# Optimization experiments

Hardware: AMD Instinct MI355X
Metric: run time of the kernel (lower is better)

Reference implementation:

```python
"""Hybrid decoder layer with parallel head groups (Hymba-style integration).

Each layer: pre-RMSNorm -> ONE combined input projection whose columns are
partitioned between two head groups that read the same normalised input:
  group A (8 heads): forgetting attention (FoX): causal softmax attention with
      data-dependent cumulative log-forget-gate bias, QK-norm, no rotary.
  group B (8 heads): dilated sliding-window attention (LongNet mixture of
      dilations (128,1),(512,4),(2048,16)), keys gathered by stride, QK-norm +
      partial rotary (first quarter of head dims, theta=500000); the three
      dilation outputs are merged weighted by their softmax denominators.
Per-group output RMSNorm + gain, concatenation over head groups, ONE output
projection, residual add; then pre-RMSNorm SwiGLU FFN, residual add.

Inputs:  x (BATCH, SEQ, D_MODEL) float32 and per-layer parameters stacked on a
leading DEPTH axis.
Output:  (BATCH, SEQ, D_MODEL).
"""
import math
import jax, jax.numpy as jnp
from jax import lax
import numpy as np

D_MODEL = 1024
BATCH = 32
SEQ = 2048
DEPTH = 1

HEAD_DIM = 64
N_HEADS = D_MODEL // HEAD_DIM
N_HEADS_FOX = N_HEADS // 2
N_HEADS_DIL = N_HEADS - N_HEADS_FOX
W_FOX = N_HEADS_FOX * HEAD_DIM
W_DIL = N_HEADS_DIL * HEAD_DIM
DILATION_PAIRS = ((128, 1), (512, 4), (2048, 16))
ROPE_THETA = 500000.0
ROPE_DIM = HEAD_DIM // 4
Q_BLOCK = 128
D_FF = -(-8 * D_MODEL // (3 * 256)) * 256
EPS = 1e-6
NEG = -1e30
IN_SPLITS = (W_FOX, 2 * W_FOX, 3 * W_FOX, 3 * W_FOX + N_HEADS_FOX,
             3 * W_FOX + N_HEADS_FOX + W_DIL, 3 * W_FOX + N_HEADS_FOX + 2 * W_DIL)
IN_COLS = 3 * W_FOX + N_HEADS_FOX + 3 * W_DIL


def rms_norm(x, g):
    xf = x.astype(jnp.float32)
    y = xf * lax.rsqrt(jnp.mean(xf * xf, axis=-1, keepdims=True) + EPS)
    return (y * g.astype(jnp.float32)).astype(x.dtype)


def partial_rope(x, pos):
    half = ROPE_DIM // 2
    inv_freq = jnp.power(jnp.float32(ROPE_THETA),
                         -jnp.arange(half, dtype=jnp.float32) * 2.0 / ROPE_DIM)
    ang = pos.astype(jnp.float32)[:, None] * inv_freq[None, :]
    cos = jnp.cos(ang)[None, :, None, :]
    sin = jnp.sin(ang)[None, :, None, :]
    x1 = x[..., :half]
    x2 = x[..., half:ROPE_DIM]
    return jnp.concatenate([x1 * cos - x2 * sin, x2 * cos + x1 * sin, x[..., ROPE_DIM:]], axis=-1)


def fox_attention(q, k, v, log_f):
    S = q.shape[1]
    c = jnp.transpose(jnp.cumsum(log_f, axis=1), (0, 2, 1))
    scale = HEAD_DIM ** -0.5
    outs = []
    for i in range(S // Q_BLOCK):
        q0, q1 = i * Q_BLOCK, (i + 1) * Q_BLOCK
        s = jnp.einsum('bqhe,bkhe->bhqk', q[:, q0:q1], k[:, :q1]) * scale
        s = s + (c[:, :, q0:q1, None] - c[:, :, None, :q1])
        mask = np.arange(q0, q1)[:, None] >= np.arange(q1)[None, :]
        s = jnp.where(mask[None, None], s, NEG)
        p = jax.nn.softmax(s, axis=-1)
        outs.append(jnp.einsum('bhqk,bkhe->bqhe', p, v[:, :q1]))
    return jnp.concatenate(outs, axis=1)


def dilated_branch(q, k, v, window, dilation):
    B, S, H, D = q.shape
    n = S // dilation
    wk = window // dilation
    pad = min(wk, n)
    bq = math.gcd(Q_BLOCK, n)
    nb = n // bq
    L = bq + pad
    scale = HEAD_DIM ** -0.5
    qs = q.reshape(B, nb, bq, dilation, H, D)
    kp = jnp.pad(k.reshape(B, n, dilation, H, D), ((0, 0), (pad, 0), (0, 0), (0, 0), (0, 0)))
    vp = jnp.pad(v.reshape(B, n, dilation, H, D), ((0, 0), (pad, 0), (0, 0), (0, 0), (0, 0)))
    starts = np.arange(nb) * bq
    idx = starts[:, None] + np.arange(L)[None, :]
    kb = kp[:, idx]
    vb = vp[:, idx]
    s = jnp.einsum('bnirhe,bnjrhe->bnrhij', qs, kb) * scale
    ii = np.arange(bq)[:, None]
    jj = np.arange(L)[None, :]
    dist = ii + pad - jj
    key_pos = starts[:, None, None] + jj[None] - pad
    mask = (dist >= 0)[None] & (dist <= wk)[None] & (key_pos >= 0)
    s = jnp.where(mask[None, :, None, None], s, NEG)
    lse = jax.nn.logsumexp(s, axis=-1)
    p = jnp.exp(s - lse[..., None])
    o = jnp.einsum('bnrhij,bnjrhe->bnirhe', p, vb).reshape(B, S, H, D)
    lse = jnp.transpose(lse, (0, 1, 4, 2, 3)).reshape(B, S, H)
    return o, lse


def dilated_attention(q, k, v):
    outs, lses = [], []
    for window, dilation in DILATION_PAIRS:
        o, l = dilated_branch(q, k, v, window, dilation)
        outs.append(o)
        lses.append(l)
    w = jax.nn.softmax(jnp.stack(lses, axis=0), axis=0)
    return jnp.sum(w[..., None] * jnp.stack(outs, axis=0), axis=0)


def setup_inputs(seed: int = 0) -> dict:
    key = jax.random.key(seed)
    ks = jax.random.split(key, 16)
    f32 = jnp.float32

    def gain(k, shape):
        return jnp.ones(shape, f32) + 0.02 * jax.random.normal(k, shape, f32)

    return {
        "x": jax.random.normal(ks[0], (BATCH, SEQ, D_MODEL), f32),
        "g_mix": gain(ks[1], (DEPTH, D_MODEL)),
        "w_in": jax.random.normal(ks[2], (DEPTH, D_MODEL, IN_COLS), f32) * D_MODEL ** -0.5,
        "b_forget": jax.random.uniform(ks[3], (DEPTH, N_HEADS_FOX), f32, minval=1.0, maxval=4.0),
        "g_q_fox": gain(ks[4], (DEPTH, HEAD_DIM)),
        "g_k_fox": gain(ks[5], (DEPTH, HEAD_DIM)),
        "g_q_dil": gain(ks[6], (DEPTH, HEAD_DIM)),
        "g_k_dil": gain(ks[7], (DEPTH, HEAD_DIM)),
        "g_out_fox": gain(ks[8], (DEPTH, W_FOX)),
        "g_out_dil": gain(ks[9], (DEPTH, W_DIL)),
        "w_out": jax.random.normal(ks[10], (DEPTH, D_MODEL, D_MODEL), f32) * D_MODEL ** -0.5,
        "g_ffn": gain(ks[11], (DEPTH, D_MODEL)),
        "w_gate": jax.random.normal(ks[12], (DEPTH, D_MODEL, D_FF), f32) * D_MODEL ** -0.5,
        "w_up": jax.random.normal(ks[13], (DEPTH, D_MODEL, D_FF), f32) * D_MODEL ** -0.5,
        "w_down": jax.random.normal(ks[14], (DEPTH, D_FF, D_MODEL), f32) * D_FF ** -0.5,
    }


def reference(x, g_mix, w_in, b_forget, g_q_fox, g_k_fox, g_q_dil, g_k_dil,
              g_out_fox, g_out_dil, w_out, g_ffn, w_gate, w_up, w_down):
    B, S, _ = x.shape
    f32 = jnp.float32
    pos = jnp.arange(S)

    def heads(t, n_h):
        return t.reshape(B, S, n_h, HEAD_DIM).astype(f32)

    for l in range(DEPTH):
        h = rms_norm(x, g_mix[l])
        proj = jnp.einsum('bsd,dc->bsc', h, w_in[l])
        qa, ka, va, fa, qd, kd, vd = jnp.split(proj, IN_SPLITS, axis=-1)

        qa = rms_norm(heads(qa, N_HEADS_FOX), g_q_fox[l])
        ka = rms_norm(heads(ka, N_HEADS_FOX), g_k_fox[l])
        va = heads(va, N_HEADS_FOX)
        log_f = jax.nn.log_sigmoid(fa.astype(f32) + b_forget[l].astype(f32))
        o_fox = fox_attention(qa, ka, va, log_f).reshape(B, S, W_FOX)

        qd = partial_rope(rms_norm(heads(qd, N_HEADS_DIL), g_q_dil[l]), pos)
        kd = partial_rope(rms_norm(heads(kd, N_HEADS_DIL), g_k_dil[l]), pos)
        vd = heads(vd, N_HEADS_DIL)
        o_dil = dilated_attention(qd, kd, vd).reshape(B, S, W_DIL)

        o = jnp.concatenate([rms_norm(o_fox, g_out_fox[l]), rms_norm(o_dil, g_out_dil[l])], axis=-1)
        x = x + jnp.einsum('bsc,cd->bsd', o.astype(x.dtype), w_out[l])

        h = rms_norm(x, g_ffn[l])
        a = jnp.einsum('bsd,df->bsf', h, w_gate[l])
        u = jnp.einsum('bsd,df->bsf', h, w_up[l])
        x = x + jnp.einsum('bsf,fd->bsd', jax.nn.silu(a) * u, w_down[l])
    return x
```

## Files before the change

kernel.hip:

```cpp
#include <hip/hip_runtime.h>
#include <hip/hip_cooperative_groups.h>
#include <cstdio>
#include <cstdint>
namespace cg = cooperative_groups;
namespace pg8 {
#define PG8_LAS __attribute__((address_space(3)))
typedef unsigned short bf16_t;
typedef short bf16x8 __attribute__((ext_vector_type(8)));
typedef float f32x4 __attribute__((ext_vector_type(4)));
typedef unsigned u32x4 __attribute__((ext_vector_type(4)));
constexpr int BM = 256, BK = 64, HALF = 128, HTB = HALF * BK * 2  , STAGE_BYTES = 8 * HTB, NXCD = 8, WGM = 8;

__host__ __device__ __forceinline__ int lds_byte(int r, int c) { const int st = (r >> 4) * 2 + (c >> 5), rr = r & 15, cc = c & 31, ob = rr * 64 + cc * 2; return st * 1024 + (ob ^ (((ob >> 9) & 1) << 5)); }
__host__ __device__ __forceinline__ void stage_rc(int b, int& R, int& C) { const int st = b / 1024, sb = b % 1024, swz = sb ^ (((sb >> 9) & 1) << 5); R = (st >> 1) * 16 + swz / 64; C = (st & 1) * 32 + (swz % 64) / 2; }
__host__ __device__ __forceinline__ int perm32(int rho) { const int n = rho >> 4, i = rho & 15; return 8 * (i >> 2) + 4 * n + (i & 3); }

struct Unit { int pm, pn; };
struct Gemm { const bf16_t* A; const bf16_t* Bt; int M, N, K; };

struct StaticOrder {
    int nM, nN, nwg, G, c;
    __host__ __device__ void init(int M, int N, int G_, int c_) { nM = M / BM; nN = N / BM; nwg = nM * nN; G = G_; c = c_; }
    __host__ __device__ bool next(int i, Unit& u) const {
        const long L = (long)i * G + c; if (L >= nwg) return false;
// ... 49 lines not shown
        PG8_STAGE(PG8_SB(0, 0), cB, voffB); PG8_STAGE(PG8_SB(0, 1), cB + hstep, voffB); PG8_STAGE(PG8_SA(0, 0), cA, voffA); PG8_STAGE(PG8_SA(0, 1), cA + hstep, voffA);
        if (wr == 1) PG8_BAR;
        PG8_WAIT_V(2); PG8_BAR;
        PG8_STAGE(PG8_SB(1, 0), cB + kstep, voffB); PG8_STAGE(PG8_SA(1, 0), cA + kstep, voffA); PG8_STAGE(PG8_SB(1, 1), cB + hstep + kstep, voffB);
        PG8_WAIT_V(6); PG8_BAR;
    } else {
        PG8_STAGE(PG8_SB(0, 0), cB, voffB); PG8_STAGE(PG8_SA(0, 0), cA, voffA); PG8_STAGE(PG8_SB(0, 1), cB + hstep, voffB); PG8_STAGE(PG8_SA(0, 1), cA + hstep, voffA);
        if (wr == 1) PG8_BAR;
        PG8_WAIT_V(4); PG8_BAR;
        PG8_STAGE(PG8_SB(1, 0), cB + kstep, voffB); PG8_STAGE(PG8_SA(1, 0), cA + kstep, voffA); PG8_STAGE(PG8_SB(1, 1), cB + hstep + kstep, voffB);
        PG8_WAIT_V(6); PG8_BAR;
    }
    for (;;) {
        const bool has_next = S.next(ui + 1, nxt);
        const char* nA = has_next ? (const char*)g.A + (size_t)nxt.pm * tstep : cA; const char* nB = has_next ? (const char*)g.Bt + (size_t)nxt.pn * tstep : cB;
        for (int t = 0; t < nt; t += 2) {
            const bool last = (t == nt - 2);
            const char* a1 = cA + (size_t)(t + 1) * kstep;
            const char* a2 = last ? nA : cA + (size_t)(t + 2) * kstep; const char* b2 = last ? nB : cB + (size_t)(t + 2) * kstep;
            const char* a3 = a2 + kstep; const char* b3 = b2 + kstep;
            if (last && has_next) S.a_ready(nxt);
            if constexpr (SP2) {
            PG8_LDB(B0, 0, 0); PG8_LDB(B1, 0, 1); PG8_SCHED; PG8_LDA(At, 0, 0); PG8_STAGE(PG8_SA(1, 1), a1 + hstep, voffA);
            PG8_WAIT_V(8); PG8_WAIT_L(0); PG8_BAR; PG8_MMA(0, 0, At, B0); PG8_MMA(0, 1, At, B1); PG8_BAR; PG8_SCHED;
            PG8_LDA(At, 0, 1); PG8_STAGE(PG8_SB(0, 0), b2, voffB); PG8_STAGE(PG8_SB(0, 1), b2 + hstep, voffB); PG8_STAGE(PG8_SA(0, 0), a2, voffA);
            PG8_WAIT_V(8); PG8_WAIT_L(0); PG8_BAR; PG8_MMA(1, 0, At, B0); PG8_MMA(1, 1, At, B1); PG8_BAR; PG8_SCHED;
            PG8_LDB(B0, 1, 0); PG8_LDB(B1, 1, 1); PG8_SCHED; PG8_LDA(At, 1, 0); PG8_STAGE(PG8_SA(0, 1), a2 + hstep, voffA);
            PG8_WAIT_V(8); PG8_WAIT_L(0); PG8_BAR; PG8_MMA(0, 0, At, B0); PG8_MMA(0, 1, At, B1); PG8_BAR; PG8_SCHED;
            PG8_LDA(At, 1, 1); PG8_STAGE(PG8_SB(1, 0), b3, voffB); PG8_STAGE(PG8_SB(1, 1), b3 + hstep, voffB); PG8_STAGE(PG8_SA(1, 0), a3, voffA);
            PG8_WAIT_V(8); PG8_WAIT_L(0); PG8_BAR; PG8_MMA(1, 0, At, B0); PG8_MMA(1, 1, At, B1); PG8_BAR; PG8_SCHED;
            } else {
            PG8_LDB(B0, 0, 0); PG8_SCHED; PG8_LDA(At, 0, 0); PG8_STAGE(PG8_SA(1, 1), a1 + hstep, voffA);
            PG8_WAIT_L(8); PG8_BAR; PG8_WAIT_L(0); PG8_MMA(0, 0, At, B0); PG8_BAR; PG8_SCHED;
            PG8_LDB(B1, 0, 1); PG8_STAGE(PG8_SB(0, 0), b2, voffB);
            PG8_BAR; PG8_WAIT_L(0); PG8_MMA(0, 1, At, B1); PG8_BAR;
            PG8_LDA(At, 0, 1); PG8_STAGE(PG8_SA(0, 0), a2, voffA);
            PG8_BAR; PG8_WAIT_L(0); PG8_MMA(1, 0, At, B0); PG8_BAR; PG8_SCHED;
            PG8_STAGE(PG8_SB(0, 1), b2 + hstep, voffB);
            PG8_WAIT_V(6); PG8_BAR; PG8_MMA(1, 1, At, B1); PG8_BAR;
            PG8_LDB(B0, 1, 0); PG8_SCHED; PG8_LDA(At, 1, 0); PG8_STAGE(PG8_SA(0, 1), a2 + hstep, voffA);
            PG8_WAIT_L(8); PG8_BAR; PG8_WAIT_L(0); PG8_MMA(0, 0, At, B0); PG8_BAR; PG8_SCHED;
            PG8_LDB(B1, 1, 1); PG8_STAGE(PG8_SB(1, 0), b3, voffB);
            PG8_BAR; PG8_WAIT_L(0); PG8_MMA(0, 1, At, B1); PG8_BAR;
            PG8_LDA(At, 1, 1); PG8_STAGE(PG8_SA(1, 0), a3, voffA);
            PG8_BAR; PG8_WAIT_L(0); PG8_MMA(1, 0, At, B0); PG8_BAR; PG8_SCHED;
            PG8_STAGE(PG8_SB(1, 1), b3 + hstep, voffB);
            PG8_WAIT_V(6); PG8_BAR; PG8_MMA(1, 1, At, B1); PG8_BAR;
            }
        }
        if constexpr (ALIGN_EPI) { if (wr == 0) PG8_BAR; }
        if constexpr (!Epi::AFTER_DRAIN) { E(acc, cur, wr, wc, fr, fq); S.done(cur); }
        if (!has_next) break;
#pragma unroll
        for (int a = 0; a < 2; ++a)
#pragma unroll
            for (int b = 0; b < 2; ++b)
#pragma unroll
                for (int m = 0; m < 4; ++m)
#pragma unroll
                    for (int n = 0; n < 2; ++n) acc[a][b][m][n] = (f32x4){0.f, 0.f, 0.f, 0.f};
        cur = nxt; cA = nA; cB = nB; ++ui;
        if constexpr (ALIGN_EPI) { if (wr == 1) PG8_BAR; }
    }
    PG8_WAIT_V(0);
    if constexpr (!ALIGN_EPI) { if (wr == 0) PG8_BAR; }
    PG8_BAR;
    if constexpr (Epi::AFTER_DRAIN) { E.fused(acc, cur, wr, wc, fr, fq, lds, wid, lane); S.done(cur); }
#undef PG8_SA
#undef PG8_SB
#undef PG8_STAGE
#undef PG8_LDA
#undef PG8_LDB
#undef PG8_MMA
#undef PG8_WAIT_V
#undef PG8_WAIT_L
#undef PG8_BAR
#undef PG8_SCHED
}
}

constexpr int BATCH = 32, SEQ = 2048, DM = 1024, MTOK = BATCH * SEQ, NQKV = 3072, FF = 2816, NGU = 2 * FF, INC = 3080;
constexpr float EPS = 1e-6f, LOG2E = 1.4426950408889634f, QSCALE = 0.125f * LOG2E;
constexpr int NTHREADS = 512, NWAVES = 8;
constexpr int LDS_BYTES = 131072 + 256 + 4096 + 256;
constexpr size_t MiB = 1u << 20;
constexpr size_t WS_GTAB = 25 * MiB + 512 * 1024, WS_CTL = 25 * MiB + 768 * 1024, CTL_BYTES = 16384;
constexpr size_t WS_WQKV = 0, WS_WO = 6 * MiB, WS_WGU = 8 * MiB, WS_WD = 19 * MiB, WS_ROPE = 25 * MiB, WS_LOGF = 26 * MiB, WS_C2 = 28 * MiB, WS_SSQ = 30 * MiB, WS_LSE = 34 * MiB;
constexpr size_t WS_QKV = 40 * MiB, WS_XN = 432 * MiB, WS_OF = 560 * MiB, WS_OD = 624 * MiB, WS_ON = WS_XN, WS_X1B = WS_QKV, WS_H = 168 * MiB, WS_END = 816 * MiB;
constexpr size_t OD_STRIDE = (size_t)MTOK * 512;
constexpr size_t HSTRIDE = (size_t)SEQ * 64 + 2048, SECS = (size_t)256 * HSTRIDE;

#define LAS __attribute__((address_space(3)))
typedef pg8::bf16_t bf16_t;
typedef pg8::f32x4 f32x4;
typedef pg8::u32x4 u32x4;
typedef unsigned u32x2 __attribute__((ext_vector_type(2)));
using pg8::cvt_pk_bf16;
__device__ __forceinline__ float bf2f(unsigned short v) { return __uint_as_float((unsigned)v << 16); }
__device__ __forceinline__ float wave_sum(float v) {
#pragma unroll
    for (int o = 1; o < 64; o <<= 1) v += __shfl_xor(v, o);
    return v;
}

__device__ __forceinline__ float xsum16(float x) { auto r = __builtin_amdgcn_permlane16_swap(__float_as_uint(x), __float_as_uint(x), false, false); return __uint_as_float(r[0]) + __uint_as_float(r[1]); }
__device__ __forceinline__ float xsum32(float x) { auto r = __builtin_amdgcn_permlane32_swap(__float_as_uint(x), __float_as_uint(x), false, false); return __uint_as_float(r[0]) + __uint_as_float(r[1]); }

struct Args {
    const float* x; const float* g_mix; const float* w_in; const float* b_forget; const float* g_q_fox; const float* g_k_fox; const float* g_q_dil; const float* g_k_dil;
    const float* g_out_fox; const float* g_out_dil; const float* w_out; const float* g_ffn; const float* w_gate; const float* w_up; const float* w_down;
    float* out; unsigned char* ws; int ph_lo, ph_hi;
};

struct EpiQKV {
    static constexpr bool PERM = true, AFTER_DRAIN = false;
    bf16_t* O; const float* gtab; const float* rope;
    __device__ __forceinline__ void operator()(const f32x4 (&acc)[2][2][4][2], const pg8::Unit& u, int wr, int wc, int fr, int fq) const {
        const int sec = u.pn >> 1;
        const bool isv = (sec == 2) || (sec == 5), isq = (sec == 0) || (sec == 3), dil = sec >= 3;
        const float* g = gtab + sec * 64;
        const size_t hbase = ((size_t)sec * 256 + (u.pn & 1) * 4 + wc) * HSTRIDE + fq * 8;
        const float qs = isq ? QSCALE : 1.f;
        f32x4 gv[2][2];
#pragma unroll
        for (int bj = 0; bj < 2; ++bj)
#pragma unroll
            for (int n = 0; n < 2; ++n) gv[bj][n] = *(const f32x4*)(g + bj * 32 + fq * 8 + n * 4) * qs;
        const bool rotu = dil && !isv;
        const bool rot = rotu && fq < 2;
        const float sgn = (fq == 0) ? -1.f : 1.f;
#pragma unroll
        for (int ai = 0; ai < 2; ++ai) {
            f32x4 cs[4][2][2];
            if (rot) {
#pragma unroll
                for (int m = 0; m < 4; ++m) { const float* rp = rope + (size_t)((u.pm * 256 + ai * 128 + wr * 64 + m * 16 + fr) & (SEQ - 1)) * 16;
#pragma unroll
                    for (int n = 0; n < 2; ++n) { cs[m][n][0] = *(const f32x4*)(rp + n * 8); cs[m][n][1] = *(const f32x4*)(rp + n * 8 + 4); } }
            }
#pragma unroll
            for (int m = 0; m < 4; ++m) {
                const int row = u.pm * 256 + ai * 128 + wr * 64 + m * 16 + fr;
                f32x4 v[2][2];
#pragma unroll
                for (int bj = 0; bj < 2; ++bj)
#pragma unroll
                    for (int n = 0; n < 2; ++n) v[bj][n] = acc[ai][bj][m][n];
                if (!isv) {
                    float ss = 0.f;
#pragma unroll
                    for (int bj = 0; bj < 2; ++bj)
#pragma unroll
                        for (int n = 0; n < 2; ++n) ss += (v[bj][n][0] * v[bj][n][0] + v[bj][n][1] * v[bj][n][1]) + (v[bj][n][2] * v[bj][n][2] + v[bj][n][3] * v[bj][n][3]);
                    ss = xsum32(xsum16(ss));
                    const float rs = __builtin_amdgcn_rsqf(ss * (1.f / 64.f) + EPS);
#pragma unroll
                    for (int bj = 0; bj < 2; ++bj)
#pragma unroll
                        for (int n = 0; n < 2; ++n) v[bj][n] = v[bj][n] * rs * gv[bj][n];
                    if (rotu) {
#pragma unroll
                        for (int n = 0; n < 2; ++n) {
                            f32x4 pr;
#pragma unroll
                            for (int e = 0; e < 4; ++e) { auto r = __builtin_amdgcn_permlane16_swap(__float_as_uint(v[0][n][e]), __float_as_uint(v[0][n][e]), false, false);
                                pr[e] = __uint_as_float((fq & 1) ? r[0] : r[1]); }
                            if (rot) {
// ... 241 lines not shown
    const bf16_t* OF = (const bf16_t*)(A.ws + WS_OF); const bf16_t* OD = (const bf16_t*)(A.ws + WS_OD); const float* LSE = (const float*)(A.ws + WS_LSE); bf16_t* ON = (bf16_t*)(A.ws + WS_ON);
    const int gw = vcu * NWAVES + wave, NGW = G * NWAVES;
    float gf[8], gd[8];
    { const f32x4 a = *(const f32x4*)(A.g_out_fox + 8 * lane), b = *(const f32x4*)(A.g_out_fox + 8 * lane + 4), c = *(const f32x4*)(A.g_out_dil + 8 * lane), d = *(const f32x4*)(A.g_out_dil + 8 * lane + 4);
#pragma unroll
      for (int e = 0; e < 4; ++e) { gf[e] = a[e]; gf[4 + e] = b[e]; gd[e] = c[e]; gd[4 + e] = d[e]; } }
    u32x4 fwn, dwn[3]; float lsn[3];
#define MERGE_LOAD(M_) do { fwn = __builtin_nontemporal_load((const u32x4*)(OF + (size_t)(M_) * 512 + 8 * lane)); \
        _Pragma("unroll") for (int i = 0; i < 3; ++i) { dwn[i] = __builtin_nontemporal_load((const u32x4*)(OD + (size_t)i * OD_STRIDE + (size_t)(M_) * 512 + 8 * lane)); lsn[i] = LSE[((size_t)i * MTOK + (M_)) * 8 + (lane >> 3)]; } } while (0)
    if (gw < MTOK) MERGE_LOAD(gw);
    for (int m = gw; m < MTOK; m += NGW) {
        const u32x4 fw = fwn; u32x4 dwc[3]; float ls[3];
#pragma unroll
        for (int i = 0; i < 3; ++i) { dwc[i] = dwn[i]; ls[i] = lsn[i]; }
        if (m + NGW < MTOK) MERGE_LOAD(m + NGW);
        float of[8], od[8] = {0.f, 0.f, 0.f, 0.f, 0.f, 0.f, 0.f, 0.f};
#pragma unroll
        for (int e = 0; e < 4; ++e) { of[2 * e] = __uint_as_float(fw[e] << 16); of[2 * e + 1] = __uint_as_float(fw[e] & 0xffff0000u); }
        const float mx = fmaxf(ls[0], fmaxf(ls[1], ls[2]));
        float wsum = 0.f;
#pragma unroll
        for (int i = 0; i < 3; ++i) {
            const float w = __builtin_amdgcn_exp2f(ls[i] - mx); wsum += w;
            const u32x4 dw = dwc[i];
#pragma unroll
            for (int e = 0; e < 4; ++e) { od[2 * e] += w * __uint_as_float(dw[e] << 16); od[2 * e + 1] += w * __uint_as_float(dw[e] & 0xffff0000u); }
        }
        const float iw = 1.f / wsum; float sf = 0.f, sd = 0.f;
#pragma unroll
        for (int e = 0; e < 8; ++e) { od[e] *= iw; sf += of[e] * of[e]; sd += od[e] * od[e]; }
        const float rf = 1.f / sqrtf(wave_sum(sf) * (1.f / 512.f) + EPS), rd = 1.f / sqrtf(wave_sum(sd) * (1.f / 512.f) + EPS);
        u32x4 a, b;
        a.x = cvt_pk_bf16(of[0] * rf * gf[0], of[1] * rf * gf[1]); a.y = cvt_pk_bf16(of[2] * rf * gf[2], of[3] * rf * gf[3]); a.z = cvt_pk_bf16(of[4] * rf * gf[4], of[5] * rf * gf[5]); a.w = cvt_pk_bf16(of[6] * rf * gf[6], of[7] * rf * gf[7]);
        b.x = cvt_pk_bf16(od[0] * rd * gd[0], od[1] * rd * gd[1]); b.y = cvt_pk_bf16(od[2] * rd * gd[2], od[3] * rd * gd[3]); b.z = cvt_pk_bf16(od[4] * rd * gd[4], od[5] * rd * gd[5]); b.w = cvt_pk_bf16(od[6] * rd * gd[6], od[7] * rd * gd[7]);
        *(u32x4*)(ON + (size_t)m * DM + 8 * lane) = a;
        *(u32x4*)(ON + (size_t)m * DM + 512 + 8 * lane) = b;
    }
}

namespace att {
typedef short bf16x8 __attribute__((ext_vector_type(8)));
typedef short s16x4 __attribute__((ext_vector_type(4)));
typedef float f32x16 __attribute__((ext_vector_type(16)));
typedef float f32x2_t __attribute__((ext_vector_type(2)));
typedef __bf16 bf16x2_t __attribute__((ext_vector_type(2)));
constexpr int KP = 144, TILE_B = 64 * KP, BUF_B = 2 * TILE_B + 256, DIL_V = 384 * KP;
constexpr float NEGBIG = -1e30f;
constexpr int NUNITS = 36 * 256;
__device__ __forceinline__ unsigned cvtpk(float lo, float hi) { f32x2_t v = {lo, hi}; bf16x2_t b = __builtin_convertvector(v, bf16x2_t); return __builtin_bit_cast(unsigned, b); }
__device__ __forceinline__ s16x4 vtr(const LAS unsigned char* p) { return __builtin_bit_cast(s16x4, __builtin_amdgcn_ds_read_tr16_b64_v4i16((LAS s16x4*)p)); }
#define ATT_MFMA(a, b, c) __builtin_amdgcn_mfma_f32_32x32x16_bf16((a), (b), (c), 0, 0, 0)

__device__ __forceinline__ void mask_blk(f32x16& s0, f32x16& s1, int bs, int W) {
#pragma unroll
    for (int i = 0; i < 16; ++i) { const int off = (i & 3) + 8 * (i >> 2);
        if ((unsigned)(bs - off) > (unsigned)W) s0[i] = NEGBIG;
        if ((unsigned)(bs - 32 - off) > (unsigned)W) s1[i] = NEGBIG; }
}
__device__ __forceinline__ void softmax_blk(f32x16& t0, f32x16& t1, float& m, float& l, f32x16& o0, f32x16& o1, u32x4 (&pw)[4]) {
    int im = max(__float_as_int(t0[0]), __float_as_int(t1[0]));
#pragma unroll
    for (int i = 1; i < 16; ++i) im = max(im, max(__float_as_int(t0[i]), __float_as_int(t1[i])));
    { auto rr = __builtin_amdgcn_permlane32_swap((unsigned)im, (unsigned)im, false, false); im = max((int)rr[0], (int)rr[1]); }
    if (__builtin_amdgcn_ballot_w64(im > 0x41000000) != 0ull) {
        float mx = fmaxf(t0[0], t1[0]);
#pragma unroll
        for (int i = 1; i < 16; ++i) mx = fmaxf(mx, fmaxf(t0[i], t1[i]));
        { auto rr = __builtin_amdgcn_permlane32_swap(__float_as_uint(mx), __float_as_uint(mx), false, false); mx = fmaxf(__uint_as_float(rr[0]), __uint_as_float(rr[1])); }
        const float dl = fmaxf(mx, 0.f), al = __builtin_amdgcn_exp2f(-dl);
        m += dl; l *= al;
#pragma unroll
        for (int i = 0; i < 16; ++i) { t0[i] -= dl; t1[i] -= dl; o0[i] *= al; o1[i] *= al; }
    }
    float ps = 0.f;
#pragma unroll
    for (int i = 0; i < 16; ++i) { t0[i] = __builtin_amdgcn_exp2f(t0[i]); t1[i] = __builtin_amdgcn_exp2f(t1[i]); ps += t0[i] + t1[i]; }
    l += ps;
#pragma unroll
    for (int sp = 0; sp < 2; ++sp) {
        pw[sp].x = cvtpk(t0[8 * sp], t0[8 * sp + 1]); pw[sp].y = cvtpk(t0[8 * sp + 2], t0[8 * sp + 3]); pw[sp].z = cvtpk(t0[8 * sp + 4], t0[8 * sp + 5]); pw[sp].w = cvtpk(t0[8 * sp + 6], t0[8 * sp + 7]);
        pw[2 + sp].x = cvtpk(t1[8 * sp], t1[8 * sp + 1]); pw[2 + sp].y = cvtpk(t1[8 * sp + 2], t1[8 * sp + 3]); pw[2 + sp].z = cvtpk(t1[8 * sp + 4], t1[8 * sp + 5]); pw[2 + sp].w = cvtpk(t1[8 * sp + 6], t1[8 * sp + 7]);
    }
}
__device__ __forceinline__ void store_blk(const f32x16& o0, const f32x16& o1, float m, float l, bf16_t* op, float* lp, int h) {
    float lt = l;
    { auto rr = __builtin_amdgcn_permlane32_swap(__float_as_uint(l), __float_as_uint(l), false, false); lt = __uint_as_float(rr[0]) + __uint_as_float(rr[1]); }
    const float il = 1.f / lt;
#pragma unroll
    for (int k = 0; k < 2; ++k) {
        {
            unsigned a0 = cvtpk(o0[8 * k] * il, o0[8 * k + 1] * il), a1 = cvtpk(o0[8 * k + 2] * il, o0[8 * k + 3] * il), b0 = cvtpk(o0[8 * k + 4] * il, o0[8 * k + 5] * il), b1 = cvtpk(o0[8 * k + 6] * il, o0[8 * k + 7] * il);
            auto r0 = __builtin_amdgcn_permlane32_swap(a0, b0, false, false); auto r1 = __builtin_amdgcn_permlane32_swap(a1, b1, false, false);
            u32x4 w; w.x = r0[0]; w.y = r1[0]; w.z = r0[1]; w.w = r1[1];
            *(u32x4*)(op + 16 * k + 8 * h) = w;
        }
        {
            unsigned a0 = cvtpk(o1[8 * k] * il, o1[8 * k + 1] * il), a1 = cvtpk(o1[8 * k + 2] * il, o1[8 * k + 3] * il), b0 = cvtpk(o1[8 * k + 4] * il, o1[8 * k + 5] * il), b1 = cvtpk(o1[8 * k + 6] * il, o1[8 * k + 7] * il);
            auto r0 = __builtin_amdgcn_permlane32_swap(a0, b0, false, false); auto r1 = __builtin_amdgcn_permlane32_swap(a1, b1, false, false);
            u32x4 w; w.x = r0[0]; w.y = r1[0]; w.z = r0[1]; w.w = r1[1];
            *(u32x4*)(op + 32 + 16 * k + 8 * h) = w;
        }
    }
    if (lp && h == 0) *lp = m + __builtin_amdgcn_logf(lt);
}

__device__ __forceinline__ void fox_unit(LAS unsigned char* lds, const bf16_t* __restrict__ QKV, const float* __restrict__ c2, bf16_t* __restrict__ Oout, int bh, int p0, int tid, int lane, int wave) {
    const int b = bh >> 3, hh = bh & 7, r32 = lane & 31, h = lane >> 5;
    const bf16_t* base = QKV + (size_t)bh * HSTRIDE;
    const float* cc = c2 + (size_t)bh * SEQ;
    const int wqA = p0 + 32 * wave, wqB = p0 + 32 * (15 - wave), tA = wqA >> 6, tB = wqB >> 6;
    bf16x8 qfA[4], qfB[4];
#pragma unroll
    for (int ks = 0; ks < 4; ++ks) { qfA[ks] = *(const bf16x8*)(base + (size_t)(wqA + r32) * 64 + 16 * ks + 8 * h); qfB[ks] = *(const bf16x8*)(base + (size_t)(wqB + r32) * 64 + 16 * ks + 8 * h); }
    const float cqA = cc[wqA + r32], cqB = cc[wqB + r32];
    const int n_st = (p0 + 512) >> 7;
    const int skey = tid >> 3, sch = tid & 7;
    const bf16_t* gk = base + SECS + (size_t)skey * 64 + sch * 8;
    const size_t tstep = (size_t)64 * 64;
    const int soff = skey * KP + sch * 16, coff = (tid >> 6) * BUF_B + 2 * TILE_B + (tid & 63) * 4;
    u32x4 kreg0 = *(const u32x4*)gk, vreg0 = *(const u32x4*)(gk + SECS), kreg1 = *(const u32x4*)(gk + tstep), vreg1 = *(const u32x4*)(gk + tstep + SECS); float creg = 0.f;
    if (tid < 128) creg = cc[tid];
    *(LAS u32x4*)(lds + soff) = kreg0; *(LAS u32x4*)(lds + TILE_B + soff) = vreg0; *(LAS u32x4*)(lds + BUF_B + soff) = kreg1; *(LAS u32x4*)(lds + BUF_B + TILE_B + soff) = vreg1;
    if (tid < 128) *(LAS float*)(lds + coff) = creg;
    __syncthreads();
    float mA = 0.f, lA = 0.f, mB = 0.f, lB = 0.f; f32x16 oA0, oA1, oB0, oB1;
#pragma unroll
    for (int i = 0; i < 16; ++i) { oA0[i] = 0.f; oA1[i] = 0.f; oB0[i] = 0.f; oB1[i] = 0.f; }
    const int i16 = lane & 15, vq = i16 >> 2, vp = i16 & 3, vblk = (lane >> 4) & 1;
    const int voff = (4 * h + vq) * KP + (16 * vblk + 4 * vp) * 2;
    for (int st = 0; st < n_st; ++st) {
        const int cur = st & 1; const bool more = st + 1 < n_st;
        if (more) { const bf16_t* gn = gk + (size_t)(2 * st + 2) * tstep; kreg0 = *(const u32x4*)gn; vreg0 = *(const u32x4*)(gn + SECS); kreg1 = *(const u32x4*)(gn + tstep); vreg1 = *(const u32x4*)(gn + tstep + SECS);
                    if (tid < 128) creg = cc[(st + 1) * 128 + tid]; }
#pragma unroll 1
        for (int sub = 0; sub < 2; ++sub) {
        const int tk0 = st * 128 + sub * 64, tix = 2 * st + sub;
        if (tix <= tB) {
            const bool doA = tix <= tA;
            const LAS unsigned char* kb_ = lds + (cur * 2 + sub) * BUF_B; const LAS unsigned char* vb_ = kb_ + TILE_B; const LAS float* cb_ = (const LAS float*)(kb_ + 2 * TILE_B);
            f32x16 sA0, sA1, sB0, sB1;
            { const float cmA = cqA - mA, cmB = cqB - mB;
#pragma unroll
            for (int g = 0; g < 4; ++g) { const f32x4 c0 = *(const LAS f32x4*)(cb_ + 8 * g + 4 * h), c1 = *(const LAS f32x4*)(cb_ + 32 + 8 * g + 4 * h);
#pragma unroll
                for (int e = 0; e < 4; ++e) { sA0[4 * g + e] = cmA - c0[e]; sA1[4 * g + e] = cmA - c1[e]; sB0[4 * g + e] = cmB - c0[e]; sB1[4 * g + e] = cmB - c1[e]; } } }
#pragma unroll
            for (int kh = 0; kh < 2; ++kh) { bf16x8 kf[4];
#pragma unroll
                for (int k2 = 0; k2 < 2; ++k2) { const int ks = 2 * kh + k2; kf[2 * k2] = *(const LAS bf16x8*)(kb_ + r32 * KP + (16 * ks + 8 * h) * 2); kf[2 * k2 + 1] = *(const LAS bf16x8*)(kb_ + (32 + r32) * KP + (16 * ks + 8 * h) * 2); }
                __builtin_amdgcn_sched_barrier(0);
#pragma unroll
                for (int k2 = 0; k2 < 2; ++k2) { const int ks = 2 * kh + k2; sB0 = ATT_MFMA(kf[2 * k2], qfB[ks], sB0); sB1 = ATT_MFMA(kf[2 * k2 + 1], qfB[ks], sB1); }
                if (doA) {
#pragma unroll
                    for (int k2 = 0; k2 < 2; ++k2) { const int ks = 2 * kh + k2; sA0 = ATT_MFMA(kf[2 * k2], qfA[ks], sA0); sA1 = ATT_MFMA(kf[2 * k2 + 1], qfA[ks], sA1); }
                }
            }
            if (tix == tB) mask_blk(sB0, sB1, wqB + r32 - tk0 - 4 * h, 4096);
            u32x4 pA[4], pB[4];
            if (doA) {
                if (tix == tA) mask_blk(sA0, sA1, wqA + r32 - tk0 - 4 * h, 4096);
                softmax_blk(sA0, sA1, mA, lA, oA0, oA1, pA);
            }
            softmax_blk(sB0, sB1, mB, lB, oB0, oB1, pB);
#pragma unroll
            for (int idx = 0; idx < 4; ++idx) {
                const LAS unsigned char* vp_ = vb_ + (16 * idx) * KP + voff;
                const s16x4 a0 = vtr(vp_), a1 = vtr(vp_ + 8 * KP), b0 = vtr(vp_ + 64), b1 = vtr(vp_ + 8 * KP + 64);
                const bf16x8 vf0 = __builtin_shufflevector(a0, a1, 0, 1, 2, 3, 4, 5, 6, 7), vf1 = __builtin_shufflevector(b0, b1, 0, 1, 2, 3, 4, 5, 6, 7);
                const bf16x8 pfB = __builtin_bit_cast(bf16x8, pB[idx]);
                oB0 = ATT_MFMA(vf0, pfB, oB0); oB1 = ATT_MFMA(vf1, pfB, oB1);
                if (doA) { const bf16x8 pfA = __builtin_bit_cast(bf16x8, pA[idx]); oA0 = ATT_MFMA(vf0, pfA, oA0); oA1 = ATT_MFMA(vf1, pfA, oA1); }
            }
        }
        }
        if (more) { const int nb = (cur ^ 1) * 2 * BUF_B; *(LAS u32x4*)(lds + nb + soff) = kreg0; *(LAS u32x4*)(lds + nb + TILE_B + soff) = vreg0; *(LAS u32x4*)(lds + nb + BUF_B + soff) = kreg1; *(LAS u32x4*)(lds + nb + BUF_B + TILE_B + soff) = vreg1;
                    if (tid < 128) *(LAS float*)(lds + nb + coff) = creg; }
        __syncthreads();
    }
    store_blk(oA0, oA1, mA, lA, Oout + ((size_t)b * SEQ + wqA + r32) * 512 + hh * 64, nullptr, h);
    store_blk(oB0, oB1, mB, lB, Oout + ((size_t)b * SEQ + wqB + r32) * 512 + hh * 64, nullptr, h);
}
struct DilDesc { int bh, br, dd, p0, klo, nkt, rr0; };
__device__ __forceinline__ DilDesc dil_desc(int k, int vcu, int G) {
    DilDesc d; int i;
    if (G == 256) { const int xcd = vcu >> 5, c = vcu & 31, g = k / 3, sub = k - 3 * g; d.bh = 32 * xcd + 4 * g + (c >> 3); i = (c & 7) + 8 * sub; }
    else { const int u = vcu + k * G; d.bh = u & 255; i = u >> 8; }
    if (i < 8) { d.br = 0; d.dd = 1; d.p0 = 256 * i; d.rr0 = 0; }
    else if (i < 16) { d.br = 1; d.dd = 4; d.p0 = 256 * ((i - 8) & 1); d.rr0 = (i - 8) >> 1; }
    else { d.br = 2; d.dd = 16; d.p0 = 0; d.rr0 = 2 * (i - 16); }
    d.klo = d.p0 >= 128 ? d.p0 - 128 : 0; d.nkt = d.br == 2 ? 4 : (d.p0 + 256 - d.klo) >> 6;
    return d;
}
__device__ __forceinline__ void dil_compute(const LAS unsigned char* lds, const DilDesc& c, const bf16x8 (&qf)[4], int wave, int r32, int h, int voff, f32x16& o0, f32x16& o1, float& m, float& l, size_t& qrow) {
    const int seg = c.br == 2 ? (wave >> 2) : 0, wq0 = c.br == 2 ? 32 * (wave & 3) : c.p0 + 32 * wave, rr = c.rr0 + seg, klo = c.br == 2 ? 0 : c.klo;
    const LAS unsigned char* segb = lds + seg * 2 * TILE_B;
    m = 0.f; l = 0.f;
#pragma unroll
    for (int i = 0; i < 16; ++i) { o0[i] = 0.f; o1[i] = 0.f; }
    const int t_lo = (wq0 >= 128 ? wq0 - 128 : 0) >> 6, t_hi = wq0 >> 6;
    for (int t = t_lo; t <= t_hi; ++t) {
        const int tk0 = t * 64;
        const LAS unsigned char* kb_ = segb + (tk0 - klo) * KP; const LAS unsigned char* vb_ = kb_ + DIL_V;
        f32x16 s0, s1;
#pragma unroll
        for (int i = 0; i < 16; ++i) { s0[i] = -m; s1[i] = -m; }
#pragma unroll
        for (int kh = 0; kh < 2; ++kh) { bf16x8 kf[4];
#pragma unroll
            for (int k2 = 0; k2 < 2; ++k2) { const int ks = 2 * kh + k2; kf[2 * k2] = *(const LAS bf16x8*)(kb_ + r32 * KP + (16 * ks + 8 * h) * 2); kf[2 * k2 + 1] = *(const LAS bf16x8*)(kb_ + (32 + r32) * KP + (16 * ks + 8 * h) * 2); }
            __builtin_amdgcn_sched_barrier(0);
#pragma unroll
            for (int k2 = 0; k2 < 2; ++k2) { const int ks = 2 * kh + k2; s0 = ATT_MFMA(kf[2 * k2], qf[ks], s0); s1 = ATT_MFMA(kf[2 * k2 + 1], qf[ks], s1); }
        }
        if (tk0 + 63 > wq0 || wq0 + 31 - tk0 > 128) mask_blk(s0, s1, wq0 + r32 - tk0 - 4 * h, 128);
        u32x4 pw[4];
        softmax_blk(s0, s1, m, l, o0, o1, pw);
#pragma unroll
        for (int idx = 0; idx < 4; ++idx) {
            const LAS unsigned char* vp_ = vb_ + (16 * idx) * KP + voff;
            const s16x4 a0 = vtr(vp_), a1 = vtr(vp_ + 8 * KP), b0 = vtr(vp_ + 64), b1 = vtr(vp_ + 8 * KP + 64);
            const bf16x8 vf0 = __builtin_shufflevector(a0, a1, 0, 1, 2, 3, 4, 5, 6, 7), vf1 = __builtin_shufflevector(b0, b1, 0, 1, 2, 3, 4, 5, 6, 7);
            const bf16x8 pf = __builtin_bit_cast(bf16x8, pw[idx]);
            o0 = ATT_MFMA(vf0, pf, o0); o1 = ATT_MFMA(vf1, pf, o1);
        }
    }
    qrow = (size_t)(c.bh >> 3) * SEQ + (size_t)(wq0 + r32) * c.dd + rr;
}
__device__ __forceinline__ void dil_phase(LAS unsigned char* lds, const bf16_t* __restrict__ QKV, bf16_t* __restrict__ OD, float* __restrict__ LSE, int vcu, int G, int tid, int lane, int wave) {
    const int r32 = lane & 31, h = lane >> 5, skey = tid >> 3, sch = tid & 7, soff = skey * KP + sch * 16;
    const int i16 = lane & 15, vq = i16 >> 2, vp = i16 & 3, vblk = (lane >> 4) & 1;
    const int voff = (4 * h + vq) * KP + (16 * vblk + 4 * vp) * 2;
    const int nsteps = (G == 256) ? 24 : (24 * 256 - vcu + G - 1) / G;
    if (nsteps <= 0) return;
    u32x4 krA[6], vrA[6], krB[6], vrB[6]; bf16x8 qnA[4], qnB[4];
    DilDesc dA = dil_desc(0, vcu, G), dB = dA;
#define DIL_ISSUE(D, KR, VR, QN) do { \
        const bf16_t* base_ = QKV + (size_t)(3 * 256 + (D).bh) * HSTRIDE; \
        _Pragma("unroll") for (int j = 0; j < 6; ++j) if (j < (D).nkt) { \
            const int kpos_ = (D).br == 2 ? 64 * (j & 1) : (D).klo + 64 * j, rr_ = (D).br == 2 ? (D).rr0 + (j >> 1) : (D).rr0; \
            const bf16_t* g_ = base_ + SECS + (size_t)((kpos_ + skey) * (D).dd + rr_) * 64 + sch * 8; \
            KR[j] = *(const u32x4*)g_; VR[j] = *(const u32x4*)(g_ + SECS); } \
        { const int seg_ = (D).br == 2 ? (wave >> 2) : 0, wq_ = (D).br == 2 ? 32 * (wave & 3) : (D).p0 + 32 * wave; \
          const bf16_t* q_ = base_ + (size_t)((wq_ + r32) * (D).dd + (D).rr0 + seg_) * 64 + 8 * h; \
          _Pragma("unroll") for (int ks = 0; ks < 4; ++ks) QN[ks] = *(const bf16x8*)(q_ + 16 * ks); } } while (0)
    DIL_ISSUE(dA, krA, vrA, qnA);
    if (nsteps > 1) { dB = dil_desc(1, vcu, G); DIL_ISSUE(dB, krB, vrB, qnB); }
    bool pend = false; f32x16 po0, po1; float pm = 0.f, pl = 1.f; bf16_t* pop = OD; float* plp = LSE;
#pragma unroll
    for (int i = 0; i < 16; ++i) { po0[i] = 0.f; po1[i] = 0.f; }
#define DIL_STEP(D, KR, VR, QN, KIDX) do { \
        _Pragma("unroll") for (int j = 0; j < 6; ++j) if (j < (D).nkt) { *(LAS u32x4*)(lds + j * TILE_B + soff) = KR[j]; *(LAS u32x4*)(lds + DIL_V + j * TILE_B + soff) = VR[j]; } \
        bf16x8 qf[4]; \
        _Pragma("unroll") for (int ks = 0; ks < 4; ++ks) qf[ks] = QN[ks]; \
        asm volatile("s_waitcnt lgkmcnt(0)\n\ts_barrier" ::: "memory"); \
        const DilDesc c = (D); \
        if ((KIDX) + 2 < nsteps) { (D) = dil_desc((KIDX) + 2, vcu, G); DIL_ISSUE((D), KR, VR, QN); } \
        if (pend) store_blk(po0, po1, pm, pl, pop, plp, h); \
        size_t qrow; \
        dil_compute(lds, c, qf, wave, r32, h, voff, po0, po1, pm, pl, qrow); pend = true; \
        pop = OD + (size_t)c.br * OD_STRIDE + qrow * 512 + (c.bh & 7) * 64; plp = LSE + (size_t)c.br * MTOK * 8 + qrow * 8 + (c.bh & 7); \
        asm volatile("s_waitcnt lgkmcnt(0)\n\ts_barrier" ::: "memory"); } while (0)
    for (int k = 0; k < nsteps; k += 2) {
        DIL_STEP(dA, krA, vrA, qnA, k);
        if (k + 1 >= nsteps) break;
        DIL_STEP(dB, krB, vrB, qnB, k + 1);
    }
    if (pend) store_blk(po0, po1, pm, pl, pop, plp, h);
#undef DIL_STEP
#undef DIL_ISSUE
}
__device__ __forceinline__ void attn_phase(LAS unsigned char* lds, unsigned char* ws, int vcu, int G, int tid, int lane, int wave) {
    const bf16_t* QKV = (const bf16_t*)(ws + WS_QKV); const float* c2 = (const float*)(ws + WS_C2);
    bf16_t* OF = (bf16_t*)(ws + WS_OF); bf16_t* OD = (bf16_t*)(ws + WS_OD); float* LSE = (float*)(ws + WS_LSE);
    for (int u = vcu; u < 4 * 256; u += G) fox_unit(lds, QKV, c2, OF, u & 255, (3 - (u >> 8)) * 512, tid, lane, wave);
    dil_phase(lds, QKV, OD, LSE, vcu, G, tid, lane, wave);
}
}

#define RLX_AGENT __ATOMIC_RELAXED, __HIP_MEMORY_SCOPE_AGENT
#define XB_TMO      128
#define XB_XCNT(j)  (256  + 64 * (j))
#define XB_XSUB(j)  (1280 + 64 * (j))
#define XB_XGEN(j)  (2304 + 64 * (j))
#define XB_TOP      3328
#define XB_TOPGEN   3392
#define XCD_BAR_WORDS 3456
#define XB_SPIN_CAP (1u << 18)

__device__ __forceinline__ unsigned xb_ld(unsigned* p)              { return __hip_atomic_load(p, __ATOMIC_RELAXED, __HIP_MEMORY_SCOPE_AGENT); }
__device__ __forceinline__ unsigned xb_add(unsigned* p, unsigned v) { return __hip_atomic_fetch_add(p, v, __ATOMIC_RELAXED, __HIP_MEMORY_SCOPE_AGENT); }
__device__ __forceinline__ unsigned xb_xcc_id() { return (unsigned)__builtin_amdgcn_s_getreg((3 << 11) | 20) & 0xFu; }
#define XB_SPIN(cond, bar) do { unsigned _sp = 0; while (cond) { __builtin_amdgcn_s_sleep(1); \
    if ((++_sp & 255u) == 0u) { if (xb_ld(&(bar)[XB_TMO])) break; if (_sp > XB_SPIN_CAP) { atomicAdd(&(bar)[XB_TMO], 1u); break; } } } } while (0)

struct XcdBarrier {
    unsigned* bar; unsigned x;
    volatile LAS unsigned* st;
};

__device__ __forceinline__ XcdBarrier xcd_barrier_post(unsigned* bar, volatile LAS unsigned* st) {
    XcdBarrier b; b.bar = bar; b.x = xb_xcc_id(); b.st = st;
    if (threadIdx.x == 0) (void)xb_add(&bar[XB_XCNT(b.x)], 1u);
    return b;
}
__device__ __forceinline__ void xcd_barrier_complete(unsigned* bar, unsigned x, unsigned& nloc, unsigned& nx) {
    const unsigned G = gridDim.x * gridDim.y * gridDim.z;
    unsigned sum, cnt, mine, sp = 0u;
    for (;;) {
        sum = 0u; cnt = 0u; mine = 0u;
#pragma unroll
        for (unsigned j = 0; j < 16; ++j) { const unsigned c = xb_ld(&bar[XB_XCNT(j)]); sum += c; cnt += (c > 0u) ? 1u : 0u; mine = (j == x) ? c : mine; }
        if (sum == G) break;
        __builtin_amdgcn_s_sleep(1);
        if ((++sp & 255u) == 0u) { if (xb_ld(&bar[XB_TMO])) break; if (sp > XB_SPIN_CAP) { atomicAdd(&bar[XB_TMO], 1u); break; } }
    }
    nloc = mine > 0u ? mine : 1u; nx = cnt > 0u ? cnt : 1u;
}

__device__ __forceinline__ void xcd_barrier(const XcdBarrier& b) {
    asm volatile("s_waitcnt vmcnt(0)" ::: "memory");
    __syncthreads();
    if (threadIdx.x == 0) {
        unsigned* bar = b.bar;
        __builtin_amdgcn_s_waitcnt(0);
        unsigned nloc = b.st[0], nx = b.st[1];
        if (nloc == 0u) { xcd_barrier_complete(bar, b.x, nloc, nx); b.st[0] = nloc; b.st[1] = nx; }
        const unsigned old = xb_add(&bar[XB_XSUB(b.x)], 1u);
        const unsigned gen = old / nloc;
        if (old + 1u == (gen + 1u) * nloc) {
            __builtin_amdgcn_fence(__ATOMIC_RELEASE, "agent");
            asm volatile("s_waitcnt vmcnt(0)" ::: "memory");
            const unsigned og = xb_add(&bar[XB_TOP], 1u);
            const unsigned tg = og / nx;
            if (og + 1u == (tg + 1u) * nx) xb_add(&bar[XB_TOPGEN], 1u);
            else XB_SPIN(xb_ld(&bar[XB_TOPGEN]) == tg, bar);
            __builtin_amdgcn_fence(__ATOMIC_ACQUIRE, "agent");
            xb_add(&bar[XB_XGEN(b.x)], 1u);
            asm volatile("s_waitcnt vmcnt(0)" ::: "memory");
        } else {
            XB_SPIN(xb_ld(&bar[XB_XGEN(b.x)]) == gen, bar);
            __builtin_amdgcn_fence(__ATOMIC_ACQUIRE, "agent");
            asm volatile("s_waitcnt vmcnt(0)" ::: "memory");
        }
    }
    __syncthreads();
}

__global__ void __launch_bounds__(NTHREADS, 2) fwd_kernel(Args A) {
    extern __shared__ __attribute__((aligned(16))) unsigned char lds_raw[];
    LAS unsigned char* lds = (LAS unsigned char*)lds_raw;
    const int tid = threadIdx.x, lane = tid & 63, wave = __builtin_amdgcn_readfirstlane(tid >> 6);
// ... 65 lines not shown
```

Before: 2.049 ms.

## Stage attention output stores through per-wave LDS and shrink Q prefetch buffers

Attention output tiles are now written to a per-wave LDS staging area and read back so that each lane issues full 16-byte row-contiguous global stores, instead of scattered half-row stores produced by permlane swaps. The row stride is passed explicitly, so dilated outputs with a stride factor are handled. The dilated phase also keeps a single Q register buffer that is loaded one step ahead rather than two double-buffered ones, which cuts register pressure at the cost of a shorter prefetch distance. LDS allocation grows by four 4352-byte staging slots; the other four waves reuse a region inside the existing buffer.

After: 2.030 ms. No clear change (-0.9%).

```diff
diff --git a/kernel.hip b/kernel.hip
--- a/kernel.hip
+++ b/kernel.hip
@@ -155,7 +155,7 @@
 constexpr int BATCH = 32, SEQ = 2048, DM = 1024, MTOK = BATCH * SEQ, NQKV = 3072, FF = 2816, NGU = 2 * FF, INC = 3080;
 constexpr float EPS = 1e-6f, LOG2E = 1.4426950408889634f, QSCALE = 0.125f * LOG2E;
 constexpr int NTHREADS = 512, NWAVES = 8;
-constexpr int LDS_BYTES = 131072 + 256 + 4096 + 256;
+constexpr int LDS_BYTES = 131072 + 256 + 4096 + 256 + 4 * 4352;
 constexpr size_t MiB = 1u << 20;
 constexpr size_t WS_GTAB = 25 * MiB + 512 * 1024, WS_CTL = 25 * MiB + 768 * 1024, CTL_BYTES = 16384;
 constexpr size_t WS_WQKV = 0, WS_WO = 6 * MiB, WS_WGU = 8 * MiB, WS_WD = 19 * MiB, WS_ROPE = 25 * MiB, WS_LOGF = 26 * MiB, WS_C2 = 28 * MiB, WS_SSQ = 30 * MiB, WS_LSE = 34 * MiB;
@@ -563,24 +563,27 @@
         pw[2 + sp].x = cvtpk(t1[8 * sp], t1[8 * sp + 1]); pw[2 + sp].y = cvtpk(t1[8 * sp + 2], t1[8 * sp + 3]); pw[2 + sp].z = cvtpk(t1[8 * sp + 4], t1[8 * sp + 5]); pw[2 + sp].w = cvtpk(t1[8 * sp + 6], t1[8 * sp + 7]);
     }
 }
-__device__ __forceinline__ void store_blk(const f32x16& o0, const f32x16& o1, float m, float l, bf16_t* op, float* lp, int h) {
+__device__ __forceinline__ void store_blk(const f32x16& o0, const f32x16& o1, float m, float l, bf16_t* op, int rstride, float* lp, LAS unsigned char* stg, int lane) {
+    const int r32 = lane & 31, h = lane >> 5;
     float lt = l;
     { auto rr = __builtin_amdgcn_permlane32_swap(__float_as_uint(l), __float_as_uint(l), false, false); lt = __uint_as_float(rr[0]) + __uint_as_float(rr[1]); }
     const float il = 1.f / lt;
-#pragma unroll
-    for (int k = 0; k < 2; ++k) {
-        {
-            unsigned a0 = cvtpk(o0[8 * k] * il, o0[8 * k + 1] * il), a1 = cvtpk(o0[8 * k + 2] * il, o0[8 * k + 3] * il), b0 = cvtpk(o0[8 * k + 4] * il, o0[8 * k + 5] * il), b1 = cvtpk(o0[8 * k + 6] * il, o0[8 * k + 7] * il);
-            auto r0 = __builtin_amdgcn_permlane32_swap(a0, b0, false, false); auto r1 = __builtin_amdgcn_permlane32_swap(a1, b1, false, false);
-            u32x4 w; w.x = r0[0]; w.y = r1[0]; w.z = r0[1]; w.w = r1[1];
-            *(u32x4*)(op + 16 * k + 8 * h) = w;
-        }
-        {
-            unsigned a0 = cvtpk(o1[8 * k] * il, o1[8 * k + 1] * il), a1 = cvtpk(o1[8 * k + 2] * il, o1[8 * k + 3] * il), b0 = cvtpk(o1[8 * k + 4] * il, o1[8 * k + 5] * il), b1 = cvtpk(o1[8 * k + 6] * il, o1[8 * k + 7] * il);
-            auto r0 = __builtin_amdgcn_permlane32_swap(a0, b0, false, false); auto r1 = __builtin_amdgcn_permlane32_swap(a1, b1, false, false);
-            u32x4 w; w.x = r0[0]; w.y = r1[0]; w.z = r0[1]; w.w = r1[1];
-            *(u32x4*)(op + 32 + 16 * k + 8 * h) = w;
-        }
+    LAS unsigned char* wp = stg + r32 * 136 + 8 * h;
+#pragma unroll
+    for (int g = 0; g < 4; ++g) {
+        u32x2 w0, w1;
+        w0.x = cvtpk(o0[4 * g] * il, o0[4 * g + 1] * il); w0.y = cvtpk(o0[4 * g + 2] * il, o0[4 * g + 3] * il);
+        w1.x = cvtpk(o1[4 * g] * il, o1[4 * g + 1] * il); w1.y = cvtpk(o1[4 * g + 2] * il, o1[4 * g + 3] * il);
+        *(LAS u32x2*)(wp + 16 * g) = w0; *(LAS u32x2*)(wp + 64 + 16 * g) = w1;
+    }
+    const int ch = lane & 7;
+#pragma unroll
+    for (int ps = 0; ps < 4; ++ps) {
+        const int rw = ps * 8 + (lane >> 3);
+        const LAS unsigned char* rp = stg + rw * 136 + ch * 16;
+        const u32x2 a = *(const LAS u32x2*)rp, b = *(const LAS u32x2*)(rp + 8);
+        u32x4 v; v.x = a.x; v.y = a.y; v.z = b.x; v.w = b.y;
+        *(u32x4*)(op + (long)(rw - r32) * rstride + ch * 8) = v;
     }
     if (lp && h == 0) *lp = m + __builtin_amdgcn_logf(lt);
 }
@@ -659,8 +662,9 @@
                     if (tid < 128) *(LAS float*)(lds + nb + coff) = creg; }
         __syncthreads();
     }
-    store_blk(oA0, oA1, mA, lA, Oout + ((size_t)b * SEQ + wqA + r32) * 512 + hh * 64, nullptr, h);
-    store_blk(oB0, oB1, mB, lB, Oout + ((size_t)b * SEQ + wqB + r32) * 512 + hh * 64, nullptr, h);
+    LAS unsigned char* stg = lds + (wave < 4 ? 110592 + wave * 4352 : 131072 + 256 + 4096 + 256 + (wave - 4) * 4352);
+    store_blk(oA0, oA1, mA, lA, Oout + ((size_t)b * SEQ + wqA + r32) * 512 + hh * 64, 512, nullptr, stg, lane);
+    store_blk(oB0, oB1, mB, lB, Oout + ((size_t)b * SEQ + wqB + r32) * 512 + hh * 64, 512, nullptr, stg, lane);
 }
 struct DilDesc { int bh, br, dd, p0, klo, nkt, rr0; };
 __device__ __forceinline__ DilDesc dil_desc(int k, int vcu, int G) {
@@ -714,41 +718,46 @@
     const int voff = (4 * h + vq) * KP + (16 * vblk + 4 * vp) * 2;
     const int nsteps = (G == 256) ? 24 : (24 * 256 - vcu + G - 1) / G;
     if (nsteps <= 0) return;
-    u32x4 krA[6], vrA[6], krB[6], vrB[6]; bf16x8 qnA[4], qnB[4];
+    u32x4 krA[6], vrA[6], krB[6], vrB[6]; bf16x8 qn[4];
     DilDesc dA = dil_desc(0, vcu, G), dB = dA;
-#define DIL_ISSUE(D, KR, VR, QN) do { \
+#define DIL_ISSUE(D, KR, VR) do { \
         const bf16_t* base_ = QKV + (size_t)(3 * 256 + (D).bh) * HSTRIDE; \
         _Pragma("unroll") for (int j = 0; j < 6; ++j) if (j < (D).nkt) { \
             const int kpos_ = (D).br == 2 ? 64 * (j & 1) : (D).klo + 64 * j, rr_ = (D).br == 2 ? (D).rr0 + (j >> 1) : (D).rr0; \
             const bf16_t* g_ = base_ + SECS + (size_t)((kpos_ + skey) * (D).dd + rr_) * 64 + sch * 8; \
-            KR[j] = *(const u32x4*)g_; VR[j] = *(const u32x4*)(g_ + SECS); } \
-        { const int seg_ = (D).br == 2 ? (wave >> 2) : 0, wq_ = (D).br == 2 ? 32 * (wave & 3) : (D).p0 + 32 * wave; \
-          const bf16_t* q_ = base_ + (size_t)((wq_ + r32) * (D).dd + (D).rr0 + seg_) * 64 + 8 * h; \
-          _Pragma("unroll") for (int ks = 0; ks < 4; ++ks) QN[ks] = *(const bf16x8*)(q_ + 16 * ks); } } while (0)
-    DIL_ISSUE(dA, krA, vrA, qnA);
-    if (nsteps > 1) { dB = dil_desc(1, vcu, G); DIL_ISSUE(dB, krB, vrB, qnB); }
-    bool pend = false; f32x16 po0, po1; float pm = 0.f, pl = 1.f; bf16_t* pop = OD; float* plp = LSE;
+            KR[j] = *(const u32x4*)g_; VR[j] = *(const u32x4*)(g_ + SECS); } } while (0)
+#define DIL_ISSUE_Q(D) do { \
+        const bf16_t* base_ = QKV + (size_t)(3 * 256 + (D).bh) * HSTRIDE; \
+        const int seg_ = (D).br == 2 ? (wave >> 2) : 0, wq_ = (D).br == 2 ? 32 * (wave & 3) : (D).p0 + 32 * wave; \
+        const bf16_t* q_ = base_ + (size_t)((wq_ + r32) * (D).dd + (D).rr0 + seg_) * 64 + 8 * h; \
+        _Pragma("unroll") for (int ks = 0; ks < 4; ++ks) qn[ks] = *(const bf16x8*)(q_ + 16 * ks); } while (0)
+    DIL_ISSUE(dA, krA, vrA); DIL_ISSUE_Q(dA);
+    if (nsteps > 1) { dB = dil_desc(1, vcu, G); DIL_ISSUE(dB, krB, vrB); }
+    bool pend = false; f32x16 po0, po1; float pm = 0.f, pl = 1.f; bf16_t* pop = OD; float* plp = LSE; int prs = 512;
+    LAS unsigned char* stg = lds + (wave < 4 ? 110592 + wave * 4352 : 131072 + 256 + 4096 + 256 + (wave - 4) * 4352);
 #pragma unroll
     for (int i = 0; i < 16; ++i) { po0[i] = 0.f; po1[i] = 0.f; }
-#define DIL_STEP(D, KR, VR, QN, KIDX) do { \
+#define DIL_STEP(D, DOTHER, KR, VR, KIDX) do { \
         _Pragma("unroll") for (int j = 0; j < 6; ++j) if (j < (D).nkt) { *(LAS u32x4*)(lds + j * TILE_B + soff) = KR[j]; *(LAS u32x4*)(lds + DIL_V + j * TILE_B + soff) = VR[j]; } \
         bf16x8 qf[4]; \
-        _Pragma("unroll") for (int ks = 0; ks < 4; ++ks) qf[ks] = QN[ks]; \
+        _Pragma("unroll") for (int ks = 0; ks < 4; ++ks) qf[ks] = qn[ks]; \
         asm volatile("s_waitcnt lgkmcnt(0)\n\ts_barrier" ::: "memory"); \
         const DilDesc c = (D); \
-        if ((KIDX) + 2 < nsteps) { (D) = dil_desc((KIDX) + 2, vcu, G); DIL_ISSUE((D), KR, VR, QN); } \
-        if (pend) store_blk(po0, po1, pm, pl, pop, plp, h); \
+        if ((KIDX) + 2 < nsteps) { (D) = dil_desc((KIDX) + 2, vcu, G); DIL_ISSUE((D), KR, VR); } \
+        if ((KIDX) + 1 < nsteps) DIL_ISSUE_Q(DOTHER); \
+        if (pend) store_blk(po0, po1, pm, pl, pop, prs, plp, stg, lane); \
         size_t qrow; \
         dil_compute(lds, c, qf, wave, r32, h, voff, po0, po1, pm, pl, qrow); pend = true; \
-        pop = OD + (size_t)c.br * OD_STRIDE + qrow * 512 + (c.bh & 7) * 64; plp = LSE + (size_t)c.br * MTOK * 8 + qrow * 8 + (c.bh & 7); \
+        pop = OD + (size_t)c.br * OD_STRIDE + qrow * 512 + (c.bh & 7) * 64; plp = LSE + (size_t)c.br * MTOK * 8 + qrow * 8 + (c.bh & 7); prs = c.dd * 512; \
         asm volatile("s_waitcnt lgkmcnt(0)\n\ts_barrier" ::: "memory"); } while (0)
     for (int k = 0; k < nsteps; k += 2) {
-        DIL_STEP(dA, krA, vrA, qnA, k);
+        DIL_STEP(dA, dB, krA, vrA, k);
         if (k + 1 >= nsteps) break;
-        DIL_STEP(dB, krB, vrB, qnB, k + 1);
-    }
-    if (pend) store_blk(po0, po1, pm, pl, pop, plp, h);
+        DIL_STEP(dB, dA, krB, vrB, k + 1);
+    }
+    if (pend) store_blk(po0, po1, pm, pl, pop, prs, plp, stg, lane);
 #undef DIL_STEP
+#undef DIL_ISSUE_Q
 #undef DIL_ISSUE
 }
 __device__ __forceinline__ void attn_phase(LAS unsigned char* lds, unsigned char* ws, int vcu, int G, int tid, int lane, int wave) {
```
